# Optimization experiments

Measured on AMD Instinct MI355X. Metric: run time of the kernel, lower is better.

## Reference

```python
import jax
import jax.numpy as jnp
from jax import lax

D_MODEL = 1024
BATCH = 4
SEQ = 8192
DEPTH = 4


HEAD_DIM = 64
N_MIX_HEADS = D_MODEL // HEAD_DIM
HEADS_A = (3 * N_MIX_HEADS) // 8
HEADS_B = (3 * N_MIX_HEADS) // 8
HEADS_C = N_MIX_HEADS - HEADS_A - HEADS_B
Q_LORA = D_MODEL // 4
KV_LORA = D_MODEL // 8
QK_NOPE = HEAD_DIM
QK_ROPE = HEAD_DIM // 2
V_DIM_A = HEAD_DIM
DILATED_PAIRS = ((128, 1), (512, 4), (2048, 16))
GRID_W = 64
NA_ROWS = 8
NA_COLS = 16
NA_QCOLS = 16
NA_KCOLS = 2 * NA_COLS
D_FF = 4 * D_MODEL
ROPE_THETA = 10000.0
Q_BLOCK = 128
NORM_EPS = 1e-6
NEG_INF = -1e30

COLS_A = Q_LORA + KV_LORA + QK_ROPE
COLS_B = 3 * HEADS_B * HEAD_DIM
COLS_C = 3 * HEADS_C * HEAD_DIM
IN_COLS = COLS_A + COLS_B + COLS_C
WIDTH_A = HEADS_A * V_DIM_A
WIDTH_B = HEADS_B * HEAD_DIM
WIDTH_C = HEADS_C * HEAD_DIM
MIX_WIDTH = WIDTH_A + WIDTH_B + WIDTH_C


def rms_norm(x, g):
    xf = x.astype(jnp.float32)
    y = xf * lax.rsqrt(jnp.mean(xf * xf, axis=-1, keepdims=True) + NORM_EPS)
    return (y * g.astype(jnp.float32)).astype(x.dtype)


def rope(x, pos):
    half = x.shape[-1] // 2
    inv_freq = ROPE_THETA ** (-jnp.arange(half, dtype=jnp.float32) / half)
    ang = pos[:, None] * inv_freq[None, :]
    cos = jnp.cos(ang)[None, :, None, :]
    sin = jnp.sin(ang)[None, :, None, :]
    x1 = x[..., :half].astype(jnp.float32)
    x2 = x[..., half:].astype(jnp.float32)
    return jnp.concatenate([x1 * cos - x2 * sin, x1 * sin + x2 * cos], axis=-1).astype(x.dtype)


def dense_attention(q, k, v):
    b, s, h, dq = q.shape
    scale = dq ** -0.5
    qb = q.reshape(b, s // Q_BLOCK, Q_BLOCK, h, dq).transpose(1, 0, 2, 3, 4)

    def one_block(q_blk):
        sc = jnp.einsum('bqhd,bkhd->bhqk', q_blk, k, preferred_element_type=jnp.float32) * scale
        p = jax.nn.softmax(sc, axis=-1)
        return jnp.einsum('bhqk,bkhd->bqhd', p.astype(v.dtype), v)

    o = lax.map(one_block, qb)
    return o.transpose(1, 0, 2, 3, 4).reshape(b, s, h, v.shape[-1])


def banded_attention(q, k, v, half):
    bq, n, h, d = q.shape
    blk = half
    nb = -(-n // blk)
    n_pad = nb * blk
    qp = jnp.pad(q, ((0, 0), (0, n_pad - n), (0, 0), (0, 0))).reshape(bq, nb, blk, h, d)
    pad_kv = ((0, 0), (blk, n_pad - n + blk), (0, 0), (0, 0))
    kp = jnp.pad(k, pad_kv).reshape(bq, nb + 2, blk, h, d)
    vp = jnp.pad(v, pad_kv).reshape(bq, nb + 2, blk, h, d)
    kw = jnp.concatenate([kp[:, :-2], kp[:, 1:-1], kp[:, 2:]], axis=2)
    vw = jnp.concatenate([vp[:, :-2], vp[:, 1:-1], vp[:, 2:]], axis=2)
    q_idx = jnp.arange(n_pad).reshape(nb, blk)
    k_idx = jnp.arange(nb)[:, None] * blk - blk + jnp.arange(3 * blk)[None, :]
    mask = ((jnp.abs(q_idx[:, :, None] - k_idx[:, None, :]) <= half)
            & (k_idx[:, None, :] >= 0) & (k_idx[:, None, :] < n))
    sc = jnp.einsum('bnqhd,bnkhd->bnhqk', qp, kw, preferred_element_type=jnp.float32) * (d ** -0.5)
    sc = jnp.where(mask[None, :, None], sc, NEG_INF)
    m = jnp.max(sc, axis=-1, keepdims=True)
    p = jnp.exp(sc - m)
    den = jnp.sum(p, axis=-1)
    o = jnp.einsum('bnhqk,bnkhd->bnqhd', p.astype(v.dtype), vw).astype(jnp.float32)
    o = o / den.transpose(0, 1, 3, 2)[..., None]
    lse = (m[..., 0] + jnp.log(den)).transpose(0, 1, 3, 2)
    o = o.reshape(bq, n_pad, h, d)[:, :n]
    lse = lse.reshape(bq, n_pad, h)[:, :n]
    return o, lse


def dilated_sliding_attention(q, k, v):
    b, s, h, d = q.shape
    outs, lses = [], []
    for window, dil in DILATED_PAIRS:
        n = s // dil
        qc = q.reshape(b, n, dil, h, d).transpose(0, 2, 1, 3, 4).reshape(b * dil, n, h, d)
        kc = k.reshape(b, n, dil, h, d).transpose(0, 2, 1, 3, 4).reshape(b * dil, n, h, d)
        vc = v.reshape(b, n, dil, h, d).transpose(0, 2, 1, 3, 4).reshape(b * dil, n, h, d)
        o, lse = banded_attention(qc, kc, vc, window // (2 * dil))
        outs.append(o.reshape(b, dil, n, h, d).transpose(0, 2, 1, 3, 4).reshape(b, s, h, d))
        lses.append(lse.reshape(b, dil, n, h).transpose(0, 2, 1, 3).reshape(b, s, h))
    w = jax.nn.softmax(jnp.stack(lses, axis=-1), axis=-1)
    o = jnp.sum(jnp.stack(outs, axis=-1) * w[:, :, :, None, :], axis=-1)
    return o.astype(q.dtype)


def neighbourhood_attention(q, k, v, rpb):
    b, s, h, d = q.shape
    rows = s // GRID_W
    kr_win = min(NA_ROWS, rows)
    q_rows = kr_win
    k_rows = min(2 * kr_win, rows)
    nrb = -(-rows // q_rows)
    rows_pad = nrb * q_rows
    ncb = GRID_W // NA_QCOLS
    qg = jnp.pad(q.reshape(b, rows, GRID_W, h, d), ((0, 0), (0, rows_pad - rows), (0, 0), (0, 0), (0, 0)))
    qg = qg.reshape(b, nrb, q_rows, ncb, NA_QCOLS, h, d).transpose(0, 1, 3, 2, 4, 5, 6)
    r_q = jnp.arange(rows_pad).reshape(nrb, q_rows)
    r_start = jnp.clip(r_q - kr_win // 2, 0, rows - kr_win)
    c_q = jnp.arange(GRID_W).reshape(ncb, NA_QCOLS)
    c_start = jnp.clip(c_q - NA_COLS // 2, 0, GRID_W - NA_COLS)
    kr_idx = (jnp.clip(jnp.arange(nrb) * q_rows - kr_win // 2, 0, rows - k_rows)[:, None]
              + jnp.arange(k_rows)[None, :])
    kc_idx = (jnp.clip(jnp.arange(ncb) * NA_QCOLS - NA_COLS // 2, 0, GRID_W - NA_KCOLS)[:, None]
              + jnp.arange(NA_KCOLS)[None, :])
    kgrid = k.reshape(b, rows, GRID_W, h, d)
    vgrid = v.reshape(b, rows, GRID_W, h, d)
    ri = kr_idx[:, None, :, None]
    ci = kc_idx[None, :, None, :]
    kg = kgrid[:, ri, ci]
    vg = vgrid[:, ri, ci]
    row_ok = (kr_idx[:, None, :] >= r_start[:, :, None]) & (kr_idx[:, None, :] < r_start[:, :, None] + kr_win)
    col_ok = (kc_idx[:, None, :] >= c_start[:, :, None]) & (kc_idx[:, None, :] < c_start[:, :, None] + NA_COLS)
    dr = jnp.clip(kr_idx[:, None, :] - r_q[:, :, None], -(NA_ROWS - 1), NA_ROWS - 1) + (NA_ROWS - 1)
    dc = jnp.clip(kc_idx[:, None, :] - c_q[:, :, None], -(NA_COLS - 1), NA_COLS - 1) + (NA_COLS - 1)
    bias = rpb[:, dr[:, None, :, None, :, None], dc[None, :, None, :, None, :]]
    mask = row_ok[:, None, :, None, :, None] & col_ok[None, :, None, :, None, :]
    sc = jnp.einsum('bnmiphd,bnmjqhd->bnmhipjq', qg, kg, preferred_element_type=jnp.float32) * (d ** -0.5)
    sc = sc + bias.transpose(1, 2, 0, 3, 4, 5, 6).astype(jnp.float32)[None]
    sc = jnp.where(mask[:, :, None][None], sc, NEG_INF)
    shp = sc.shape
    p = jax.nn.softmax(sc.reshape(shp[:-2] + (k_rows * NA_KCOLS,)), axis=-1).reshape(shp)
    o = jnp.einsum('bnmhipjq,bnmjqhd->bnmiphd', p.astype(v.dtype), vg)
    o = o.transpose(0, 1, 3, 2, 4, 5, 6).reshape(b, rows_pad, GRID_W, h, d)[:, :rows]
    return o.reshape(b, s, h, d)


def setup_inputs(seed: int = 0) -> dict:
    key = jax.random.key(seed)
    ks = jax.random.split(key, 16)

    def normal(k, shape, scale):
        return jax.random.normal(k, shape, dtype=jnp.float32) * scale

    def gain(k, shape):
        return 1.0 + 0.02 * jax.random.normal(k, shape, dtype=jnp.float32)

    return {
        "x": normal(ks[0], (BATCH, SEQ, D_MODEL), 1.0),
        "g_mix": gain(ks[1], (DEPTH, D_MODEL)),
        "w_in": normal(ks[2], (DEPTH, D_MODEL, IN_COLS), D_MODEL ** -0.5),
        "q_norm": gain(ks[3], (DEPTH, Q_LORA)),
        "w_uq": normal(ks[4], (DEPTH, Q_LORA, HEADS_A * (QK_NOPE + QK_ROPE)), Q_LORA ** -0.5),
        "kv_norm": gain(ks[5], (DEPTH, KV_LORA)),
        "w_ukv": normal(ks[6], (DEPTH, KV_LORA, HEADS_A * (QK_NOPE + V_DIM_A)), KV_LORA ** -0.5),
        "rpb": normal(ks[7], (DEPTH, HEADS_C, 2 * NA_ROWS - 1, 2 * NA_COLS - 1), 0.1),
        "out_norm_a": gain(ks[8], (DEPTH, WIDTH_A)),
        "out_norm_b": gain(ks[9], (DEPTH, WIDTH_B)),
        "out_norm_c": gain(ks[10], (DEPTH, WIDTH_C)),
        "w_out": normal(ks[11], (DEPTH, MIX_WIDTH, D_MODEL), MIX_WIDTH ** -0.5),
        "g_mlp": gain(ks[12], (DEPTH, D_MODEL)),
        "w_mlp_in": normal(ks[13], (DEPTH, D_MODEL, D_FF), D_MODEL ** -0.5),
        "w_mlp_out": normal(ks[14], (DEPTH, D_FF, D_MODEL), D_FF ** -0.5),
        "g_final": gain(ks[15], (D_MODEL,)),
    }


def reference(x, g_mix, w_in, q_norm, w_uq, kv_norm, w_ukv, rpb, out_norm_a, out_norm_b, out_norm_c,
              w_out, g_mlp, w_mlp_in, w_mlp_out, g_final):
    b, s, _ = x.shape
    pos = jnp.arange(s, dtype=jnp.float32)
    for l in range(DEPTH):
        h = rms_norm(x, g_mix[l])
        proj = h @ w_in[l]
        p_a = proj[..., :COLS_A]
        p_b = proj[..., COLS_A:COLS_A + COLS_B]
        p_c = proj[..., COLS_A + COLS_B:]
        c_q = p_a[..., :Q_LORA]
        c_kv = p_a[..., Q_LORA:Q_LORA + KV_LORA]
        k_pe = p_a[..., Q_LORA + KV_LORA:]
        qa = (rms_norm(c_q, q_norm[l]) @ w_uq[l]).reshape(b, s, HEADS_A, QK_NOPE + QK_ROPE)
        kva = (rms_norm(c_kv, kv_norm[l]) @ w_ukv[l]).reshape(b, s, HEADS_A, QK_NOPE + V_DIM_A)
        k_pe = jnp.broadcast_to(rope(k_pe[:, :, None, :], pos), (b, s, HEADS_A, QK_ROPE))
        qa = jnp.concatenate([qa[..., :QK_NOPE], rope(qa[..., QK_NOPE:], pos)], axis=-1)
        ka = jnp.concatenate([kva[..., :QK_NOPE], k_pe], axis=-1)
        o_a = dense_attention(qa, ka, kva[..., QK_NOPE:])
        pb = p_b.reshape(b, s, 3, HEADS_B, HEAD_DIM)
        o_b = dilated_sliding_attention(rope(pb[:, :, 0], pos), rope(pb[:, :, 1], pos), pb[:, :, 2])
        pc = p_c.reshape(b, s, 3, HEADS_C, HEAD_DIM)
        o_c = neighbourhood_attention(pc[:, :, 0], pc[:, :, 1], pc[:, :, 2], rpb[l])
        mixed = jnp.concatenate([
            rms_norm(o_a.reshape(b, s, WIDTH_A), out_norm_a[l]),
            rms_norm(o_b.reshape(b, s, WIDTH_B), out_norm_b[l]),
            rms_norm(o_c.reshape(b, s, WIDTH_C), out_norm_c[l]),
        ], axis=-1)
        x = x + mixed @ w_out[l]
        h2 = rms_norm(x, g_mlp[l])
        x = x + jnp.square(jax.nn.relu(h2 @ w_mlp_in[l])) @ w_mlp_out[l]
    return rms_norm(x, g_final)
```

## Files before the change

kernel.hip:

```cpp
#include <hip/hip_runtime.h>
#include <hip/hip_cooperative_groups.h>
#include <cstdio>
#include <cmath>
#include <cstring>
namespace cg = cooperative_groups;

#ifndef ONE_LAUNCH
#define ONE_LAUNCH 1
#endif

#define DI __device__ __forceinline__
typedef unsigned short bf16_t;
typedef short bf16x8 __attribute__((ext_vector_type(8)));
typedef short s16x4 __attribute__((ext_vector_type(4)));
typedef float f32x16 __attribute__((ext_vector_type(16)));
typedef float f32x2 __attribute__((ext_vector_type(2)));
typedef float f32x4 __attribute__((ext_vector_type(4)));
typedef __bf16 bf2_t __attribute__((ext_vector_type(2)));
typedef unsigned u32x4 __attribute__((ext_vector_type(4)));
typedef unsigned u32x2 __attribute__((ext_vector_type(2)));
typedef __attribute__((address_space(3))) s16x4 lds_s16x4;

constexpr int SEQ = 8192, NB = 4, NTOK = NB * SEQ, DM = 1024, NLAYER = 4;
constexpr int N_IN_PAD = 2560, N_UQ_PAD = 768, N_UKV = 768, DFF = 4096;
constexpr int NTHR = 512;

constexpr size_t SZ_XB = (size_t)NTOK * DM * 2;
constexpr size_t SZ_WIN = (size_t)N_IN_PAD * 1024 * 2, SZ_WUQ = (size_t)N_UQ_PAD * 256 * 2, SZ_WUKV = (size_t)N_UKV * 128 * 2,
                 SZ_WOUT = (size_t)1024 * 1024 * 2, SZ_W1 = (size_t)DFF * 1024 * 2, SZ_W2 = (size_t)1024 * DFF * 2;
constexpr size_t LW_WIN = 0, LW_WUQ = LW_WIN + SZ_WIN, LW_WUKV = LW_WUQ + SZ_WUQ, LW_WOUT = LW_WUKV + SZ_WUKV, LW_W1 = LW_WOUT + SZ_WOUT,
                 LW_W2 = LW_W1 + SZ_W1, LW_SIZE = LW_W2 + SZ_W2;
constexpr size_t OFF_XB = 0, OFF_W = OFF_XB + SZ_XB, OFF_TAB = OFF_W + NLAYER * LW_SIZE;
constexpr size_t OFF_COS32 = OFF_TAB, OFF_SIN32 = OFF_COS32 + (size_t)SEQ * 32 * 4, OFF_COS16 = OFF_SIN32 + (size_t)SEQ * 32 * 4,
                 OFF_SIN16 = OFF_COS16 + (size_t)SEQ * 16 * 4, OFF_ATT = OFF_SIN16 + (size_t)SEQ * 16 * 4;
constexpr size_t SZ_T384 = (size_t)NTOK * 384 * 2, SZ_QA = (size_t)NB * 6 * SEQ * 96 * 2, SZ_H6 = (size_t)NB * 6 * SEQ * 64 * 2,
                 SZ_H4 = (size_t)NB * 4 * SEQ * 64 * 2;
constexpr size_t OFF_CQKV = OFF_ATT;
constexpr size_t OFF_OA = OFF_CQKV;
constexpr size_t OFF_QA = OFF_CQKV + SZ_T384, OFF_KA = OFF_QA + SZ_QA, OFF_VA = OFF_KA + SZ_QA;
constexpr size_t OFF_QB = OFF_VA + SZ_H6, OFF_KB = OFF_QB + SZ_H6, OFF_VB = OFF_KB + SZ_H6;
constexpr size_t OFF_QC = OFF_VB + SZ_H6, OFF_KC = OFF_QC + SZ_H4, OFF_VC = OFF_KC + SZ_H4;
constexpr size_t OFF_OB = OFF_VC + SZ_H4, OFF_LSEB = OFF_OB + 3 * SZ_T384, OFF_OC = OFF_LSEB + (size_t)3 * NTOK * 6 * 4;
constexpr size_t OFF_SSQ = OFF_OC + (size_t)NTOK * 256 * 2;
constexpr size_t OFF_PX1 = OFF_SSQ, OFF_PX2 = OFF_PX1 + (size_t)NTOK * 16 * 4, OFF_PQ = OFF_PX2 + (size_t)NTOK * 16 * 4, OFF_PKV = OFF_PQ + (size_t)NTOK * 4 * 4;
constexpr size_t OFF_END = OFF_PKV + (size_t)NTOK * 2 * 4;
constexpr size_t OFF_MIXED = OFF_QA;
constexpr size_t OFF_HID = OFF_ATT;
static_assert(OFF_HID + (size_t)NTOK * DFF * 2 <= OFF_SSQ, "hid fits");
static_assert(OFF_MIXED + (size_t)NTOK * DM * 2 <= OFF_VA, "mixed fits");

struct Params {
  const float *x, *g_mix, *w_in, *q_norm, *w_uq, *kv_norm, *w_ukv, *rpb, *on_a, *on_b, *on_c, *w_out, *g_mlp, *w_mlp_in, *w_mlp_out, *g_final;
  float* out; char* ws;
  float qscaleA, qscaleB;
};
__shared__ __attribute__((aligned(1024))) char g_smem[131072];
#define NI __device__ __forceinline__
DI const Params& kparams() { return *(const Params*)__builtin_amdgcn_kernarg_segment_ptr(); }

DI unsigned cvtpk(float lo, float hi) { f32x2 v = {lo, hi}; bf2_t b = __builtin_convertvector(v, bf2_t); return __builtin_bit_cast(unsigned, b); }
DI bf16_t f2bf(float x) { return (bf16_t)(cvtpk(x, 0.f) & 0xffffu); }
DI float bf2f(unsigned h) { return __uint_as_float(h << 16); }
DI int crow(int i, int h) { return (i & 3) + 8 * (i >> 2) + 4 * h; }
#define MFMA32(a, b, c) __builtin_amdgcn_mfma_f32_32x32x16_bf16((a), (b), (c), 0, 0, 0)
DI float fdot2bf(unsigned a, float c) { bf2_t v = __builtin_bit_cast(bf2_t, a); return __builtin_amdgcn_fdot2_f32_bf16(v, v, c, false); }
DI float swap_max(float v) { auto rr = __builtin_amdgcn_permlane32_swap(__float_as_uint(v), __float_as_uint(v), false, false); return fmaxf(__uint_as_float(rr[0]), __uint_as_float(rr[1])); }
DI float swap_sum(float v) { auto rr = __builtin_amdgcn_permlane32_swap(__float_as_uint(v), __float_as_uint(v), false, false); return __uint_as_float(rr[0]) + __uint_as_float(rr[1]); }

constexpr int ATT_LDS = 45056;
#define FOR_TILES(NN, MT, NT, BODY) { const bool xm_ = gridDim.x == 256; const int st_ = xm_ ? (bid >> 3) : bid, sp_ = xm_ ? 32 : (int)gridDim.x, cn_ = xm_ ? 16 * (NN) : (NTOK / 256) * (NN); \
  for (int j_ = st_; j_ < cn_; j_ += sp_) { int MT = j_ / (NN); const int NT = j_ - MT * (NN); if (xm_) MT += (bid & 7) * 16; BODY } }
DI int otid() { int t = threadIdx.x; asm volatile("" : "+v"(t)); return t; }
DI int obid() { int t = blockIdx.x; asm volatile("" : "+s"(t)); return t; }

template <int NSLOT, class Epi>
DI void gemm_tile(const bf16_t* __restrict__ A, int lda, const bf16_t* __restrict__ Bt, int ldb, int K, int m0, int n0, const Epi& epi, const int tid, const float* pin) {
  const int lane = tid & 63, w = tid >> 6, wm = w >> 2, wn = w & 3, r32 = lane & 31, hi = lane >> 5;
  char* smem = g_smem;
  const int lrow = lane >> 3;
  const int c0 = (lane & 7) ^ (lane >> 4), c1 = (lane & 7) ^ ((lane >> 4) | 4);
  const char* Ab = (const char*)(A + (size_t)m0 * lda);
  const char* Bb = (const char*)(Bt + (size_t)n0 * ldb);
  const unsigned oa0 = (unsigned)(((w * 32 + lrow) * lda + c0 * 8) * 2), oa1 = (unsigned)(((w * 32 + lrow) * lda + c1 * 8) * 2);
  const unsigned ob0 = (unsigned)(((w * 32 + lrow) * ldb + c0 * 8) * 2), ob1 = (unsigned)(((w * 32 + lrow) * ldb + c1 * 8) * 2);
  const int dma_off = (w * 32) * 128 + lane * 16;
  f32x16 acc[4][2];
#pragma unroll
  for (int mi = 0; mi < 4; ++mi)
#pragma unroll
    for (int nj = 0; nj < 2; ++nj)
#pragma unroll
      for (int i = 0; i < 16; ++i) acc[mi][nj][i] = 0.f;
  const int nk = K >> 6;
  const int sw = (r32 >> 1) & 7, sh = sw >> 1, lo16 = 16 * (hi ^ (sw & 1));
  const int a_off = (wm * 128 + r32) * 128 + lo16;
  const int b_off = 32768 + (wn * 64 + r32) * 128 + lo16;
  __syncthreads();
  {
    char* sa = smem + dma_off;
#pragma unroll
    for (int j = 0; j < 4; ++j) {
      __builtin_amdgcn_global_load_lds((const unsigned*)(Ab + (size_t)(j * 8 * lda) * 2 + ((j & 1) ? oa1 : oa0)), (unsigned*)(sa + j * 1024), 16, 0, 0);
      __builtin_amdgcn_global_load_lds((const unsigned*)(Bb + (size_t)(j * 8 * ldb) * 2 + ((j & 1) ? ob1 : ob0)), (unsigned*)(sa + 32768 + j * 1024), 16, 0, 0);
    }
  }
  for (int kt = 0; kt < nk; ++kt) {
    __syncthreads();
    if (kt + 1 < nk) {
      char* sa = smem + ((kt + 1) & 1) * 65536 + dma_off;
      const int k0 = (kt + 1) * 64;
#pragma unroll
      for (int j = 0; j < 4; ++j) {
        __builtin_amdgcn_global_load_lds((const unsigned*)(Ab + (size_t)(j * 8 * lda + k0) * 2 + ((j & 1) ? oa1 : oa0)), (unsigned*)(sa + j * 1024), 16, 0, 0);
        __builtin_amdgcn_global_load_lds((const unsigned*)(Bb + (size_t)(j * 8 * ldb + k0) * 2 + ((j & 1) ? ob1 : ob0)), (unsigned*)(sa + 32768 + j * 1024), 16, 0, 0);
      }
    }
    const char* sb = smem + (kt & 1) * 65536;
#pragma unroll
    for (int ks = 0; ks < 4; ++ks) {
      const int koff = 32 * (ks ^ sh);
      bf16x8 af[4], bfr[2];
#pragma unroll
      for (int mi = 0; mi < 4; ++mi) af[mi] = *(const bf16x8*)(sb + a_off + mi * 4096 + koff);
#pragma unroll
      for (int nj = 0; nj < 2; ++nj) bfr[nj] = *(const bf16x8*)(sb + b_off + nj * 4096 + koff);
#pragma unroll
      for (int mi = 0; mi < 4; ++mi)
#pragma unroll
        for (int nj = 0; nj < 2; ++nj) acc[mi][nj] = MFMA32(af[mi], bfr[nj], acc[mi][nj]);
    }
  }
  float* rstd_s = (float*)smem;
  if (NSLOT > 0) {
    __syncthreads();
    if (tid < 256) {
      const float* pr = pin + (size_t)(m0 + tid) * NSLOT;
      float sacc = 0.f;
      if (NSLOT >= 4) {
#pragma unroll
        for (int q = 0; q < NSLOT / 4; ++q) { const f32x4 v = *(const f32x4*)(pr + 4 * q); sacc += (v[0] + v[1]) + (v[2] + v[3]); }
      } else {
#pragma unroll
        for (int q = 0; q < NSLOT; ++q) sacc += pr[q];
      }
      rstd_s[tid] = rsqrtf(sacc / (float)K + 1e-6f);
    }
    __syncthreads();
  }
  int lane2 = lane, w2 = w; asm volatile("" : "+v"(lane2), "+v"(w2));
  epi(acc, m0, (w2 >> 2) * 128, n0 + (w2 & 3) * 64, lane2, rstd_s);
}
DI void row_ssq_put(float v, float* dst, int lane) {
// ... 214 lines not shown
#pragma unroll
    for (int i = 0; i < 16; ++i) { p0[i] = 0.f; p1[i] = 0.f; }
#pragma unroll
    for (int d0 = 0; d0 < DQ / 16; ++d0) {
      const bf16x8 k0 = *(const bf16x8*)(Ks + r32 * KST + d0 * 32 + hi * 16);
      const bf16x8 k1 = *(const bf16x8*)(Ks + (32 + r32) * KST + d0 * 32 + hi * 16);
      p0 = MFMA32(k0, qr[d0], p0); p1 = MFMA32(k1, qr[d0], p1);
    }
    if (MODE == 1) {
      const int nq = it.n0 + qi, kb = it.n0 - 64 + 64 * t;
#pragma unroll
      for (int i = 0; i < 16; ++i) {
        const int nk = kb + crow(i, hi), nk2 = nk + 32;
        const int d1 = nq - nk, d2 = nq - nk2;
        const bool ok1 = (d1 <= 64) && (d1 >= -64) && (nk >= 0) && (nk < it.N);
        const bool ok2 = (d2 <= 64) && (d2 >= -64) && (nk2 >= 0) && (nk2 < it.N);
        p0[i] = ok1 ? p0[i] : -INFINITY; p1[i] = ok2 ? p1[i] : -INFINITY;
      }
    }
    if (MODE == 2) {
      const int rq = 8 * it.nrb + (qi >> 4), cq = 16 * it.ncb + (qi & 15);
      const int rs_ = min(max(rq - 4, 0), 120), cs_ = min(max(cq - 8, 0), 48);
      const int kr = it.kr0 + 2 * t;
      const bool okr0 = (kr >= rs_) && (kr < rs_ + 8), okr1 = (kr + 1 >= rs_) && (kr + 1 < rs_ + 8);
      const int bi0 = (kr - rq + 7) * 31 - cq + 15;
#pragma unroll
      for (int i = 0; i < 16; ++i) {
        const int kc = it.kc0 + crow(i, hi);
        const bool okc = (kc >= cs_) && (kc < cs_ + 16);
        const bool ok0 = okc && okr0, ok1 = okc && okr1;
        const float b0 = bias_s[ok0 ? bi0 + kc : 0], b1 = bias_s[ok1 ? bi0 + 31 + kc : 0];
        p0[i] = ok0 ? p0[i] + b0 : -INFINITY; p1[i] = ok1 ? p1[i] + b1 : -INFINITY;
      }
    }
    float pmax = p0[0];
#pragma unroll
    for (int i = 1; i < 16; ++i) pmax = fmaxf(pmax, p0[i]);
#pragma unroll
    for (int i = 0; i < 16; ++i) pmax = fmaxf(pmax, p1[i]);
    pmax = swap_max(pmax);
    const float mn = fmaxf(m_run, pmax);
    const float alpha = __builtin_amdgcn_exp2f(m_run - mn);
    m_run = mn;
    float ps = 0.f;
#pragma unroll
    for (int i = 0; i < 16; ++i) { p0[i] = __builtin_amdgcn_exp2f(p0[i] - mn); ps += p0[i]; }
#pragma unroll
    for (int i = 0; i < 16; ++i) { p1[i] = __builtin_amdgcn_exp2f(p1[i] - mn); ps += p1[i]; }
    ps = swap_sum(ps);
    l_run = l_run * alpha + ps;
#pragma unroll
    for (int i = 0; i < 16; ++i) { o[0][i] *= alpha; o[1][i] *= alpha; }
    bf16x8 pb[4];
#pragma unroll
    for (int s = 0; s < 2; ++s) {
      u32x4 a = {cvtpk(p0[8 * s], p0[8 * s + 1]), cvtpk(p0[8 * s + 2], p0[8 * s + 3]), cvtpk(p0[8 * s + 4], p0[8 * s + 5]), cvtpk(p0[8 * s + 6], p0[8 * s + 7])};
      u32x4 b = {cvtpk(p1[8 * s], p1[8 * s + 1]), cvtpk(p1[8 * s + 2], p1[8 * s + 3]), cvtpk(p1[8 * s + 4], p1[8 * s + 5]), cvtpk(p1[8 * s + 6], p1[8 * s + 7])};
      pb[s] = __builtin_bit_cast(bf16x8, a); pb[2 + s] = __builtin_bit_cast(bf16x8, b);
    }
#pragma unroll
    for (int db = 0; db < 2; ++db)
#pragma unroll
      for (int s = 0; s < 4; ++s) {
        const s16x4 lo = __builtin_amdgcn_ds_read_tr16_b64_v4i16((lds_s16x4*)(Vs + db * 4096 + (16 * s) * 64 + vrd));
        const s16x4 hh = __builtin_amdgcn_ds_read_tr16_b64_v4i16((lds_s16x4*)(Vs + db * 4096 + (16 * s + 8) * 64 + vrd));
        const bf16x8 a = {lo[0], lo[1], lo[2], lo[3], hh[0], hh[1], hh[2], hh[3]};
        o[db] = MFMA32(a, pb[s], o[db]);
      }
  }
  const float inv = 1.f / l_run;
  const int bq = qpos;
  bf16_t* orow = it.out + (size_t)bq * it.ldo;
#pragma unroll
  for (int db = 0; db < 2; ++db)
#pragma unroll
    for (int g = 0; g < 4; ++g) {
      u32x2 v = {cvtpk(o[db][4 * g] * inv, o[db][4 * g + 1] * inv), cvtpk(o[db][4 * g + 2] * inv, o[db][4 * g + 3] * inv)};
      *(u32x2*)(orow + db * 32 + 8 * g + 4 * hi) = v;
    }
  if (MODE == 1) { if (hi == 0) it.lse[(size_t)bq * 6] = m_run + __builtin_amdgcn_logf(l_run); }
}

DI void attn_dense_skew(const bf16_t* __restrict__ Q, const bf16_t* __restrict__ K, const bf16_t* __restrict__ V, int q0, bf16_t* __restrict__ out,
                        char* smem, const int tid, const int grp) {
  constexpr int DQ = 96, CPR = 12, KST = 208, NT = SEQ / 64, STG = 64 * KST + 8192;
  const int lane = tid & 63, w = tid >> 6, r32 = lane & 31, hi = lane >> 5;
  const int qpos = q0 + w * 32 + r32;
  bf16x8 qr[DQ / 16];
#pragma unroll
  for (int d0 = 0; d0 < DQ / 16; ++d0) qr[d0] = *(const bf16x8*)(Q + (size_t)qpos * DQ + d0 * 16 + hi * 8);
  f32x16 o[2];
#pragma unroll
  for (int i = 0; i < 16; ++i) { o[0][i] = 0.f; o[1][i] = 0.f; }
  float m_run = -1e30f, l_run = 0.f;
  u32x4 rk[3], rv[2];
  auto load = [&](int t) {
#pragma unroll
    for (int i = 0; i < 3; ++i) { const int c = tid + 256 * i, row = c / CPR, kc = c - row * CPR; rk[i] = *(const u32x4*)(K + (size_t)(t * 64 + row) * DQ + kc * 8); }
#pragma unroll
    for (int i = 0; i < 2; ++i) { const int c = tid + 256 * i, row = c >> 3, kc = c & 7; rv[i] = *(const u32x4*)(V + (size_t)(t * 64 + row) * 64 + kc * 8); }
  };
  auto store = [&](int b) {
    char* Ks = smem + b * STG; char* Vs = Ks + 64 * KST;
#pragma unroll
    for (int i = 0; i < 3; ++i) { const int c = tid + 256 * i, row = c / CPR, kc = c - row * CPR; *(u32x4*)(Ks + row * KST + kc * 16) = rk[i]; }
#pragma unroll
    for (int i = 0; i < 2; ++i) { const int c = tid + 256 * i, row = c >> 3, kc = c & 7; *(u32x4*)(Vs + (kc >> 2) * 4096 + row * 64 + (kc & 3) * 16) = rv[i]; }
  };
  const int vrd = ((lane >> 5) * 4 + ((lane & 15) >> 2)) * 64 + ((lane >> 4) & 1) * 32 + (lane & 3) * 8;
  __syncthreads();
  load(0); store(0); load(1);
  __syncthreads();
  if (grp == 1) __syncthreads();
  for (int t = 0; t < NT; ++t) {
    const char* Ks = smem + (t & 1) * STG; const char* Vs = Ks + 64 * KST;
    if (t + 1 < NT) store((t + 1) & 1);
    if (t + 2 < NT) load(t + 2);
    f32x16 p0, p1;
#pragma unroll
    for (int i = 0; i < 16; ++i) { p0[i] = 0.f; p1[i] = 0.f; }
    {
      const char* kp = Ks + r32 * KST + hi * 16;
      bf16x8 ka[2][2];
      ka[0][0] = *(const bf16x8*)(kp); ka[0][1] = *(const bf16x8*)(kp + 32 * KST);
      ka[1][0] = *(const bf16x8*)(kp + 32); ka[1][1] = *(const bf16x8*)(kp + 32 * KST + 32);
#pragma unroll
      for (int d0 = 0; d0 < DQ / 16; ++d0) {
        p0 = MFMA32(ka[d0 & 1][0], qr[d0], p0); p1 = MFMA32(ka[d0 & 1][1], qr[d0], p1);
        if (d0 + 2 < DQ / 16) { ka[d0 & 1][0] = *(const bf16x8*)(kp + (d0 + 2) * 32); ka[d0 & 1][1] = *(const bf16x8*)(kp + 32 * KST + (d0 + 2) * 32); }
      }
    }
    asm volatile("" : "+v"(p0), "+v"(p1));
    __syncthreads();
    asm volatile("" : "+v"(p0), "+v"(p1));
    s16x4 vlo[4], vhi[4];
#pragma unroll
    for (int s2 = 0; s2 < 4; ++s2) {
      vlo[s2] = __builtin_amdgcn_ds_read_tr16_b64_v4i16((lds_s16x4*)(Vs + (16 * s2) * 64 + vrd));
      vhi[s2] = __builtin_amdgcn_ds_read_tr16_b64_v4i16((lds_s16x4*)(Vs + (16 * s2 + 8) * 64 + vrd));
    }
    float pmax = p0[0];
#pragma unroll
    for (int i = 1; i < 16; ++i) pmax = fmaxf(pmax, p0[i]);
#pragma unroll
    for (int i = 0; i < 16; ++i) pmax = fmaxf(pmax, p1[i]);
    pmax = swap_max(pmax);
    const float mn = fmaxf(m_run, pmax);
    const float alpha = __builtin_amdgcn_exp2f(m_run - mn);
    m_run = mn;
    float ps = 0.f;
#pragma unroll
    for (int i = 0; i < 16; ++i) { p0[i] = __builtin_amdgcn_exp2f(p0[i] - mn); ps += p0[i]; }
#pragma unroll
    for (int i = 0; i < 16; ++i) { p1[i] = __builtin_amdgcn_exp2f(p1[i] - mn); ps += p1[i]; }
    ps = swap_sum(ps);
    l_run = l_run * alpha + ps;
#pragma unroll
    for (int i = 0; i < 16; ++i) { o[0][i] *= alpha; o[1][i] *= alpha; }
    bf16x8 pb[4];
#pragma unroll
    for (int s = 0; s < 2; ++s) {
      u32x4 a = {cvtpk(p0[8 * s], p0[8 * s + 1]), cvtpk(p0[8 * s + 2], p0[8 * s + 3]), cvtpk(p0[8 * s + 4], p0[8 * s + 5]), cvtpk(p0[8 * s + 6], p0[8 * s + 7])};
      u32x4 b = {cvtpk(p1[8 * s], p1[8 * s + 1]), cvtpk(p1[8 * s + 2], p1[8 * s + 3]), cvtpk(p1[8 * s + 4], p1[8 * s + 5]), cvtpk(p1[8 * s + 6], p1[8 * s + 7])};
      pb[s] = __builtin_bit_cast(bf16x8, a); pb[2 + s] = __builtin_bit_cast(bf16x8, b);
    }
    {
      s16x4 wlo[4], whi[4];
#pragma unroll
      for (int s2 = 0; s2 < 4; ++s2) {
        wlo[s2] = __builtin_amdgcn_ds_read_tr16_b64_v4i16((lds_s16x4*)(Vs + 4096 + (16 * s2) * 64 + vrd));
        whi[s2] = __builtin_amdgcn_ds_read_tr16_b64_v4i16((lds_s16x4*)(Vs + 4096 + (16 * s2 + 8) * 64 + vrd));
      }
#pragma unroll
      for (int s2 = 0; s2 < 4; ++s2) { const bf16x8 a = {vlo[s2][0], vlo[s2][1], vlo[s2][2], vlo[s2][3], vhi[s2][0], vhi[s2][1], vhi[s2][2], vhi[s2][3]}; o[0] = MFMA32(a, pb[s2], o[0]); }
#pragma unroll
      for (int s2 = 0; s2 < 4; ++s2) { const bf16x8 a = {wlo[s2][0], wlo[s2][1], wlo[s2][2], wlo[s2][3], whi[s2][0], whi[s2][1], whi[s2][2], whi[s2][3]}; o[1] = MFMA32(a, pb[s2], o[1]); }
    }
    asm volatile("" : "+v"(o[0]), "+v"(o[1]));
    __syncthreads();
    asm volatile("" : "+v"(o[0]), "+v"(o[1]));
  }
  if (grp == 0) __syncthreads();
  const float inv = 1.f / l_run;
  bf16_t* orow = out + (size_t)qpos * 384;
#pragma unroll
  for (int db = 0; db < 2; ++db)
#pragma unroll
    for (int g = 0; g < 4; ++g) {
      u32x2 v = {cvtpk(o[db][4 * g] * inv, o[db][4 * g + 1] * inv), cvtpk(o[db][4 * g + 2] * inv, o[db][4 * g + 3] * inv)};
      *(u32x2*)(orow + db * 32 + 8 * g + 4 * hi) = v;
    }
}

DI float wave_sum(float v) {
  v += __shfl_xor(v, 32); v += __shfl_xor(v, 16); v += __shfl_xor(v, 8); v += __shfl_xor(v, 4); v += __shfl_xor(v, 2); v += __shfl_xor(v, 1); return v;
}
DI float gain_of(const Params& p, int kind, int l, int k) {
  switch (kind) {
    case 0: return p.g_mix[l * 1024 + k];
    case 1: return p.q_norm[l * 256 + k];
    case 2: return p.kv_norm[l * 128 + k];
    case 3: return k < 384 ? p.on_a[l * 384 + k] : (k < 768 ? p.on_b[l * 384 + k - 384] : p.on_c[l * 256 + k - 768]);
    case 4: return p.g_mlp[l * 1024 + k];
    default: return 1.f;
  }
}
DI int map_col(int kind, int n) {
  if (kind == 0) {
    if (n < 384) return n;
    if (n < 448) { const int wv = n - 384, c = wv & 31, sub = wv >> 5; return c < 16 ? 384 + sub * 16 + c : -1; }
    if (n < 1600) return 416 + (n - 448);
    if (n < 2368) return 1568 + (n - 1600);
    return -1;
  }
  if (kind == 1) {
    if (n < 384) return (n >> 6) * 96 + (n & 63);
    if (n < 576) { const int wv = n - 384, g = wv >> 6, wi = wv & 63, sub = wi >> 5, c = wi & 31, hd = 2 * g + (c >> 4), fi = c & 15; return hd * 96 + 64 + sub * 16 + fi; }
    return -1;
  }
  return n;
}
DI void wtile(const Params& p, const float* src, int Nsrc, bf16_t* dst, int K, int kt, int nt, int kind, int l, char* smem, const int tid) {
  float* tile = (float*)smem;
  const int lane = tid & 63, wv = tid >> 6;
  __syncthreads();
  const int n = nt * 64 + lane, sc = map_col(kind, n);
#pragma unroll 4
  for (int r = 0; r < 8; ++r) {
    const int kl = r * 8 + wv, k = kt * 64 + kl;
    float v = 0.f;
    if (sc >= 0) v = src[(size_t)k * Nsrc + sc] * gain_of(p, kind, l, k);
    tile[kl * 65 + lane] = v;
  }
  __syncthreads();
#pragma unroll 4
  for (int r = 0; r < 8; ++r) {
    const int nl = r * 8 + wv;
    dst[(size_t)(nt * 64 + nl) * K + kt * 64 + lane] = f2bf(tile[lane * 65 + nl]);
  }
}

NI void phase_prep() {
  const Params& p = kparams(); char* smem = g_smem; const int tid = otid(), bid = obid();
  char* ws = p.ws;
  constexpr int T_WIN = (N_IN_PAD / 64) * 16, T_WUQ = (N_UQ_PAD / 64) * 4, T_WUKV = (N_UKV / 64) * 2, T_WOUT = 16 * 16, T_W1 = 64 * 16, T_W2 = 16 * 64;
  constexpr int T_L = T_WIN + T_WUQ + T_WUKV + T_WOUT + T_W1 + T_W2;
  for (int j = bid; j < NLAYER * T_L; j += gridDim.x) {
    const int l = j / T_L; int r = j - l * T_L;
    char* lw = ws + OFF_W + (size_t)l * LW_SIZE;
    if (r < T_WIN) { wtile(p, p.w_in + (size_t)l * 1024 * 2336, 2336, (bf16_t*)(lw + LW_WIN), 1024, r & 15, r >> 4, 0, l, smem, tid); continue; }
    r -= T_WIN;
    if (r < T_WUQ) { wtile(p, p.w_uq + (size_t)l * 256 * 576, 576, (bf16_t*)(lw + LW_WUQ), 256, r & 3, r >> 2, 1, l, smem, tid); continue; }
    r -= T_WUQ;
    if (r < T_WUKV) { wtile(p, p.w_ukv + (size_t)l * 128 * 768, 768, (bf16_t*)(lw + LW_WUKV), 128, r & 1, r >> 1, 2, l, smem, tid); continue; }
    r -= T_WUKV;
    if (r < T_WOUT) { wtile(p, p.w_out + (size_t)l * 1024 * 1024, 1024, (bf16_t*)(lw + LW_WOUT), 1024, r & 15, r >> 4, 3, l, smem, tid); continue; }
    r -= T_WOUT;
    if (r < T_W1) { wtile(p, p.w_mlp_in + (size_t)l * 1024 * 4096, 4096, (bf16_t*)(lw + LW_W1), 1024, r & 15, r >> 4, 4, l, smem, tid); continue; }
    r -= T_W1;
    wtile(p, p.w_mlp_out + (size_t)l * 4096 * 1024, 1024, (bf16_t*)(lw + LW_W2), 4096, r & 63, r >> 6, 5, l, smem, tid);
  }
  const size_t gtid = (size_t)bid * NTHR + tid, gsz = (size_t)gridDim.x * NTHR;
  bf16_t* xb = (bf16_t*)(ws + OFF_XB);
  {
    const int lane = tid & 63, gw = bid * (NTHR / 64) + (tid >> 6), nw = gridDim.x * (NTHR / 64);
    float* px1 = (float*)(ws + OFF_PX1);
    for (int row = gw; row < NTOK; row += nw) {
      float ss = 0.f;
#pragma unroll
      for (int j = 0; j < 4; ++j) {
        const f32x4 a = *(const f32x4*)(p.x + (size_t)row * DM + j * 256 + lane * 4);
        ss += a[0] * a[0] + a[1] * a[1] + a[2] * a[2] + a[3] * a[3];
        u32x2 o = {cvtpk(a[0], a[1]), cvtpk(a[2], a[3])};
        *(u32x2*)(xb + (size_t)row * DM + j * 256 + lane * 4) = o;
      }
      ss = wave_sum(ss);
      if (lane < 16) px1[(size_t)row * 16 + lane] = lane == 0 ? ss : 0.f;
    }
  }
  float* c32 = (float*)(ws + OFF_COS32); float* s32 = (float*)(ws + OFF_SIN32); float* c16 = (float*)(ws + OFF_COS16); float* s16 = (float*)(ws + OFF_SIN16);
  for (size_t i = gtid; i < (size_t)SEQ * 48; i += gsz) {
    int pos, fi; float invf; float *cd, *sd;
    if (i < (size_t)SEQ * 32) { pos = (int)(i >> 5); fi = (int)(i & 31); invf = __builtin_amdgcn_exp2f(-(float)fi * (13.287712379549449f / 32.f)); cd = c32 + i; sd = s32 + i; }
    else { const size_t j = i - (size_t)SEQ * 32; pos = (int)(j >> 4); fi = (int)(j & 15); invf = __builtin_amdgcn_exp2f(-(float)fi * (13.287712379549449f / 16.f)); cd = c16 + j; sd = s16 + j; }
    const float ang = (float)pos * invf;
    const double rev = (double)ang * 0.15915494309189535;
    const float fr = (float)(rev - rint(rev));
    *cd = __builtin_amdgcn_cosf(fr); *sd = __builtin_amdgcn_sinf(fr);
  }
}

NI void phase_g1(int l_) {
  const Params& p = kparams(); char* smem = g_smem; const int l = __builtin_amdgcn_readfirstlane(l_); const int tid = otid(), bid = obid(); (void)tid; (void)bid;
  char* ws = p.ws;
  EpiG1 e;
  e.cqkv = (bf16_t*)(ws + OFF_CQKV); e.KA = (bf16_t*)(ws + OFF_KA); e.qB = (bf16_t*)(ws + OFF_QB); e.qC = (bf16_t*)(ws + OFF_QC);
  e.cos32 = (const float*)(ws + OFF_COS32); e.sin32 = (const float*)(ws + OFF_SIN32); e.cos16 = (const float*)(ws + OFF_COS16); e.sin16 = (const float*)(ws + OFF_SIN16);
  e.qs = p.qscaleB; e.pq = (float*)(ws + OFF_PQ); e.pkv = (float*)(ws + OFF_PKV);
  const bf16_t* A = (const bf16_t*)(ws + OFF_XB);
  const bf16_t* Bt = (const bf16_t*)(ws + OFF_W + (size_t)l * LW_SIZE + LW_WIN);
  constexpr int NNT = N_IN_PAD / 256;
  FOR_TILES(NNT, mt, nt, gemm_tile<16>(A, 1024, Bt, 1024, 1024, mt * 256, nt * 256, e, tid, (const float*)(ws + OFF_PX1));)
}
NI void phase_g2(int l_) {
  const Params& p = kparams(); char* smem = g_smem; const int l = __builtin_amdgcn_readfirstlane(l_); const int tid = otid(), bid = obid(); (void)tid; (void)bid;
  char* ws = p.ws;
  const bf16_t* A = (const bf16_t*)(ws + OFF_CQKV);
  EpiUQ eq; eq.QA = (bf16_t*)(ws + OFF_QA); eq.cos16 = (const float*)(ws + OFF_COS16); eq.sin16 = (const float*)(ws + OFF_SIN16); eq.qs = p.qscaleA;
  EpiUKV ek; ek.KA = (bf16_t*)(ws + OFF_KA); ek.VA = (bf16_t*)(ws + OFF_VA);
  const bf16_t* Wq = (const bf16_t*)(ws + OFF_W + (size_t)l * LW_SIZE + LW_WUQ);
  const bf16_t* Wkv = (const bf16_t*)(ws + OFF_W + (size_t)l * LW_SIZE + LW_WUKV);
  FOR_TILES(3, mt, nt, gemm_tile<4>(A, 384, Wq, 256, 256, mt * 256, nt * 256, eq, tid, (const float*)(ws + OFF_PQ));)
  FOR_TILES(3, mt, nt, gemm_tile<2>(A + 256, 384, Wkv, 128, 128, mt * 256, nt * 256, ek, tid, (const float*)(ws + OFF_PKV));)
}
NI void phase_attn(int l_) {
  const Params& p = kparams(); char* smem = g_smem; const int l = __builtin_amdgcn_readfirstlane(l_); const int tid = otid(), bid = obid(); (void)tid; (void)bid;
  char* ws = p.ws;
  constexpr int NA = 1536, NBI = 4608, NC = 1024;
  const int grp = tid >> 8, t256 = tid & 255; char* gsm = smem + grp * ATT_LDS;
  for (int i0 = bid * 2; i0 < NA; i0 += gridDim.x * 2) {
    const int i = i0 + grp, xcd = (i >> 1) & 7, j = ((i >> 4) << 1) | (i & 1);
    const int bh = (j >> 6) * 8 + xcd, qb = j & 63, b = bh / 6, h = bh - b * 6;
    attn_dense_skew((const bf16_t*)(ws + OFF_QA) + (size_t)bh * SEQ * 96, (const bf16_t*)(ws + OFF_KA) + (size_t)bh * SEQ * 96, (const bf16_t*)(ws + OFF_VA) + (size_t)bh * SEQ * 64,
                    qb * 128, (bf16_t*)(ws + OFF_OA) + (size_t)b * SEQ * 384 + h * 64, gsm, t256, grp);
  }
  for (int i0 = bid * 2; i0 < NBI; i0 += gridDim.x * 2) {
    AttnItem it{};
    const int i = i0 + grp, xcd = (i >> 1) & 7, j = ((i >> 4) << 1) | (i & 1);
    const int g = (j >> 6) * 8 + xcd, c = j & 63, br = g / 24, bh = g - br * 24, b = bh / 6, h = bh - b * 6;
    const int dil = br == 0 ? 1 : (br == 1 ? 4 : 16), cpr = 64 / dil;
    it.Q = (const bf16_t*)(ws + OFF_QB) + (size_t)bh * SEQ * 64; it.K = (const bf16_t*)(ws + OFF_KB) + (size_t)bh * SEQ * 64; it.V = (const bf16_t*)(ws + OFF_VB) + (size_t)bh * SEQ * 64;
    it.dil = dil; it.res = c / cpr; it.n0 = (c - it.res * cpr) * 128; it.N = SEQ / dil;
    it.out = (bf16_t*)(ws + OFF_OB) + (size_t)br * NTOK * 384 + (size_t)b * SEQ * 384 + h * 64; it.ldo = 384;
    it.lse = (float*)(ws + OFF_LSEB) + (size_t)br * NTOK * 6 + (size_t)b * SEQ * 6 + h;
    attn_block<64, 1>(it, gsm, t256);
  }
  for (int i0 = bid * 2; i0 < NC; i0 += gridDim.x * 2) {
    AttnItem it{};
    const int i = i0 + grp, xcd = (i >> 1) & 7, j = ((i >> 4) << 1) | (i & 1);
    const int bh = (j >> 6) * 8 + xcd, blk = j & 63, b = bh >> 2, h = bh & 3;
    it.Q = (const bf16_t*)(ws + OFF_QC) + (size_t)bh * SEQ * 64; it.K = (const bf16_t*)(ws + OFF_KC) + (size_t)bh * SEQ * 64; it.V = (const bf16_t*)(ws + OFF_VC) + (size_t)bh * SEQ * 64;
    it.nrb = blk >> 2; it.ncb = blk & 3;
    it.kr0 = min(max(8 * it.nrb - 4, 0), 112); it.kc0 = min(max(16 * it.ncb - 8, 0), 32);
    it.out = (bf16_t*)(ws + OFF_OC) + (size_t)b * SEQ * 256 + h * 64; it.ldo = 256;
    it.rpb = p.rpb + ((size_t)l * 4 + h) * 465;
    attn_block<64, 2>(it, gsm, t256);
  }
}
NI void phase_mix() {
  const Params& p = kparams(); const int tid = otid(), bid = obid();
  char* ws = p.ws;
  const int lane = tid & 63, gw = bid * (NTHR / 64) + (tid >> 6), nw = gridDim.x * (NTHR / 64);
  const bf16_t* oA = (const bf16_t*)(ws + OFF_OA); const bf16_t* oB = (const bf16_t*)(ws + OFF_OB); const bf16_t* oC = (const bf16_t*)(ws + OFF_OC);
  const float* lse = (const float*)(ws + OFF_LSEB);
  bf16_t* mixed = (bf16_t*)(ws + OFF_MIXED);
  for (int tok = gw; tok < NTOK; tok += nw) {
    float v[16];
    if (lane < 24 || lane >= 48) {
      const bf16_t* src = lane < 24 ? oA + (size_t)tok * 384 + lane * 16 : oC + (size_t)tok * 256 + (lane - 48) * 16;
      const u32x4 a = *(const u32x4*)src, b = *(const u32x4*)(src + 8);
#pragma unroll
      for (int j = 0; j < 4; ++j) { v[2 * j] = bf2f(a[j] & 0xffffu); v[2 * j + 1] = bf2f(a[j] >> 16); v[8 + 2 * j] = bf2f(b[j] & 0xffffu); v[8 + 2 * j + 1] = bf2f(b[j] >> 16); }
    } else {
      const int col = (lane - 24) * 16, hd = col >> 6;
      const float l0 = lse[(size_t)tok * 6 + hd], l1 = lse[(size_t)NTOK * 6 + (size_t)tok * 6 + hd], l2 = lse[(size_t)2 * NTOK * 6 + (size_t)tok * 6 + hd];
      const float mx = fmaxf(l0, fmaxf(l1, l2));
      float w0 = __builtin_amdgcn_exp2f(l0 - mx), w1 = __builtin_amdgcn_exp2f(l1 - mx), w2 = __builtin_amdgcn_exp2f(l2 - mx);
      const float wi = 1.f / (w0 + w1 + w2); w0 *= wi; w1 *= wi; w2 *= wi;
#pragma unroll
      for (int j = 0; j < 16; ++j) v[j] = 0.f;
#pragma unroll
      for (int br = 0; br < 3; ++br) {
        const float wb = br == 0 ? w0 : (br == 1 ? w1 : w2);
        const bf16_t* src = oB + (size_t)br * NTOK * 384 + (size_t)tok * 384 + col;
        const u32x4 a = *(const u32x4*)src, b = *(const u32x4*)(src + 8);
#pragma unroll
        for (int j = 0; j < 4; ++j) { v[2 * j] += wb * bf2f(a[j] & 0xffffu); v[2 * j + 1] += wb * bf2f(a[j] >> 16); v[8 + 2 * j] += wb * bf2f(b[j] & 0xffffu); v[8 + 2 * j + 1] += wb * bf2f(b[j] >> 16); }
      }
    }
    float ss = 0.f;
#pragma unroll
    for (int j = 0; j < 16; ++j) ss += v[j] * v[j];
    const float sa = wave_sum(lane < 24 ? ss : 0.f), sb = wave_sum((lane >= 24 && lane < 48) ? ss : 0.f), sc = wave_sum(lane >= 48 ? ss : 0.f);
    const float rs = lane < 24 ? rsqrtf(sa * (1.f / 384.f) + 1e-6f) : (lane < 48 ? rsqrtf(sb * (1.f / 384.f) + 1e-6f) : rsqrtf(sc * (1.f / 256.f) + 1e-6f));
    u32x4 oa, ob;
#pragma unroll
    for (int j = 0; j < 4; ++j) { oa[j] = cvtpk(v[2 * j] * rs, v[2 * j + 1] * rs); ob[j] = cvtpk(v[8 + 2 * j] * rs, v[8 + 2 * j + 1] * rs); }
    bf16_t* dst = mixed + (size_t)tok * 1024 + lane * 16;
    *(u32x4*)dst = oa; *(u32x4*)(dst + 8) = ob;
  }
}
NI void phase_wout(int l_) {
  const Params& p = kparams(); char* smem = g_smem; const int l = __builtin_amdgcn_readfirstlane(l_); const int tid = otid(), bid = obid(); (void)tid; (void)bid;
  char* ws = p.ws;
  EpiRes e; e.xb = (bf16_t*)(ws + OFF_XB); e.pout = (float*)(ws + OFF_PX2);
  const bf16_t* A = (const bf16_t*)(ws + OFF_MIXED);
  const bf16_t* Bt = (const bf16_t*)(ws + OFF_W + (size_t)l * LW_SIZE + LW_WOUT);
  FOR_TILES(4, mt, nt, gemm_tile<0>(A, 1024, Bt, 1024, 1024, mt * 256, nt * 256, e, tid, nullptr);)
}
NI void phase_mlp1(int l_) {
  const Params& p = kparams(); char* smem = g_smem; const int l = __builtin_amdgcn_readfirstlane(l_); const int tid = otid(), bid = obid(); (void)tid; (void)bid;
  char* ws = p.ws;
  EpiMlp1 e; e.hid = (bf16_t*)(ws + OFF_HID);
  const bf16_t* A = (const bf16_t*)(ws + OFF_XB);
  const bf16_t* Bt = (const bf16_t*)(ws + OFF_W + (size_t)l * LW_SIZE + LW_W1);
  FOR_TILES(16, mt, nt, gemm_tile<16>(A, 1024, Bt, 1024, 1024, mt * 256, nt * 256, e, tid, (const float*)(ws + OFF_PX2));)
}
// ... 82 lines not shown
```

Baseline: 9.308 ms.

## Share dense-attention K/V LDS tiles across both thread groups with triple-buffered V

```diff
diff --git a/kernel.hip b/kernel.hip
--- a/kernel.hip
+++ b/kernel.hip
@@ -67,7 +67,7 @@
 DI float swap_max(float v) { auto rr = __builtin_amdgcn_permlane32_swap(__float_as_uint(v), __float_as_uint(v), false, false); return fmaxf(__uint_as_float(rr[0]), __uint_as_float(rr[1])); }
 DI float swap_sum(float v) { auto rr = __builtin_amdgcn_permlane32_swap(__float_as_uint(v), __float_as_uint(v), false, false); return __uint_as_float(rr[0]) + __uint_as_float(rr[1]); }
 
-constexpr int ATT_LDS = 45056;
+constexpr int ATT_LDS = 53248;
 #define FOR_TILES(NN, MT, NT, BODY) { const bool xm_ = gridDim.x == 256; const int st_ = xm_ ? (bid >> 3) : bid, sp_ = xm_ ? 32 : (int)gridDim.x, cn_ = xm_ ? 16 * (NN) : (NTOK / 256) * (NN); \
   for (int j_ = st_; j_ < cn_; j_ += sp_) { int MT = j_ / (NN); const int NT = j_ - MT * (NN); if (xm_) MT += (bid & 7) * 16; BODY } }
 DI int otid() { int t = threadIdx.x; asm volatile("" : "+v"(t)); return t; }
@@ -448,9 +448,9 @@
 }
 
 DI void attn_dense_skew(const bf16_t* __restrict__ Q, const bf16_t* __restrict__ K, const bf16_t* __restrict__ V, int q0, bf16_t* __restrict__ out,
-                        char* smem, const int tid, const int grp) {
-  constexpr int DQ = 96, CPR = 12, KST = 208, NT = SEQ / 64, STG = 64 * KST + 8192;
-  const int lane = tid & 63, w = tid >> 6, r32 = lane & 31, hi = lane >> 5;
+                        char* smem, const int tid512, const int grp) {
+  constexpr int DQ = 96, CPR = 12, KST = 208, NT = SEQ / 64, KB = 64 * KST, VOFF = 2 * KB;
+  const int lane = tid512 & 63, w = (tid512 >> 6) & 3, r32 = lane & 31, hi = lane >> 5;
   const int qpos = q0 + w * 32 + r32;
   bf16x8 qr[DQ / 16];
 #pragma unroll
@@ -459,28 +459,29 @@
 #pragma unroll
   for (int i = 0; i < 16; ++i) { o[0][i] = 0.f; o[1][i] = 0.f; }
   float m_run = -1e30f, l_run = 0.f;
-  u32x4 rk[3], rv[2];
+  const int kr0 = tid512 / CPR, kc0 = tid512 - kr0 * CPR, c1 = tid512 + 512, kr1 = c1 / CPR, kc1 = c1 - kr1 * CPR, vr = tid512 >> 3, vc = tid512 & 7;
+  const bool two = tid512 < 256;
+  const bf16_t* Kp0 = K + (size_t)kr0 * DQ + kc0 * 8; const bf16_t* Kp1 = K + (size_t)kr1 * DQ + kc1 * 8; const bf16_t* Vp = V + (size_t)vr * 64 + vc * 8;
+  const int ks0 = kr0 * KST + kc0 * 16, ks1 = kr1 * KST + kc1 * 16, vs0 = VOFF + (vc >> 2) * 4096 + vr * 64 + (vc & 3) * 16;
+  u32x4 rk0, rk1 = u32x4{0u, 0u, 0u, 0u}, rv;
   auto load = [&](int t) {
-#pragma unroll
-    for (int i = 0; i < 3; ++i) { const int c = tid + 256 * i, row = c / CPR, kc = c - row * CPR; rk[i] = *(const u32x4*)(K + (size_t)(t * 64 + row) * DQ + kc * 8); }
-#pragma unroll
-    for (int i = 0; i < 2; ++i) { const int c = tid + 256 * i, row = c >> 3, kc = c & 7; rv[i] = *(const u32x4*)(V + (size_t)(t * 64 + row) * 64 + kc * 8); }
+    const size_t ro = (size_t)t * 64;
+    rk0 = *(const u32x4*)(Kp0 + ro * DQ); if (two) rk1 = *(const u32x4*)(Kp1 + ro * DQ); rv = *(const u32x4*)(Vp + ro * 64);
   };
-  auto store = [&](int b) {
-    char* Ks = smem + b * STG; char* Vs = Ks + 64 * KST;
-#pragma unroll
-    for (int i = 0; i < 3; ++i) { const int c = tid + 256 * i, row = c / CPR, kc = c - row * CPR; *(u32x4*)(Ks + row * KST + kc * 16) = rk[i]; }
-#pragma unroll
-    for (int i = 0; i < 2; ++i) { const int c = tid + 256 * i, row = c >> 3, kc = c & 7; *(u32x4*)(Vs + (kc >> 2) * 4096 + row * 64 + (kc & 3) * 16) = rv[i]; }
+  auto store = [&](int kb, int vb) {
+    char* kbp = smem + kb * KB;
+    *(u32x4*)(kbp + ks0) = rk0; if (two) *(u32x4*)(kbp + ks1) = rk1; *(u32x4*)(smem + vb * 8192 + vs0) = rv;
   };
   const int vrd = ((lane >> 5) * 4 + ((lane & 15) >> 2)) * 64 + ((lane >> 4) & 1) * 32 + (lane & 3) * 8;
   __syncthreads();
-  load(0); store(0); load(1);
+  load(0); store(0, 0); load(1);
   __syncthreads();
   if (grp == 1) __syncthreads();
+  int vcur = 0;
   for (int t = 0; t < NT; ++t) {
-    const char* Ks = smem + (t & 1) * STG; const char* Vs = Ks + 64 * KST;
-    if (t + 1 < NT) store((t + 1) & 1);
+    const int vnext = vcur == 2 ? 0 : vcur + 1;
+    const char* Ks = smem + (t & 1) * KB; const char* Vs = smem + VOFF + vcur * 8192;
+    if (t + 1 < NT) store((t + 1) & 1, vnext);
     if (t + 2 < NT) load(t + 2);
     f32x16 p0, p1;
 #pragma unroll
@@ -545,6 +546,7 @@
     asm volatile("" : "+v"(o[0]), "+v"(o[1]));
     __syncthreads();
     asm volatile("" : "+v"(o[0]), "+v"(o[1]));
+    vcur = vnext;
   }
   if (grp == 0) __syncthreads();
   const float inv = 1.f / l_run;
@@ -688,7 +690,7 @@
     const int i = i0 + grp, xcd = (i >> 1) & 7, j = ((i >> 4) << 1) | (i & 1);
     const int bh = (j >> 6) * 8 + xcd, qb = j & 63, b = bh / 6, h = bh - b * 6;
     attn_dense_skew((const bf16_t*)(ws + OFF_QA) + (size_t)bh * SEQ * 96, (const bf16_t*)(ws + OFF_KA) + (size_t)bh * SEQ * 96, (const bf16_t*)(ws + OFF_VA) + (size_t)bh * SEQ * 64,
-                    qb * 128, (bf16_t*)(ws + OFF_OA) + (size_t)b * SEQ * 384 + h * 64, gsm, t256, grp);
+                    qb * 128, (bf16_t*)(ws + OFF_OA) + (size_t)b * SEQ * 384 + h * 64, smem, tid, grp);
   }
   for (int i0 = bid * 2; i0 < NBI; i0 += gridDim.x * 2) {
     AttnItem it{};
```

After: 9.157 ms. About the same (-1.6%).
